# Performance work log

Hardware: AMD Instinct MI355X
Metric: run time of the kernel (lower is better)

## Reference

```python
import math
import jax, jax.numpy as jnp
from jax import lax

D_MODEL = 2048
BATCH = 1
SEQ = 16384
DEPTH = 1
DEC_BATCH = 16
DEC_SEQ = 16
PAST_LEN = 1024

CHUNK = 64
Q_BLOCK = 128
N_HEADS_A = 16
HEAD_DIM_A = 128
IDX_HEADS = 16
IDX_DIM = 64
TOPK_MAX = 256
REL_BUCKETS = 32
REL_MAX_DIST = 128
N_HEADS_B = 16
QK_NOPE_DIM = 128
ROPE_DIM = 64
V_DIM_B = 128
Q_LORA = 512
KV_LORA = 256
ROPE_THETA = 10000.0
MLA_SCALE = (QK_NOPE_DIM + ROPE_DIM) ** -0.5
A_SCALE = HEAD_DIM_A ** -0.5
D_FF = 4 * D_MODEL
EPS = 1e-6
NEG_INF = -1e30
COL_SIZES = (N_HEADS_A * HEAD_DIM_A, N_HEADS_A * HEAD_DIM_A, N_HEADS_A * HEAD_DIM_A,
             IDX_HEADS * IDX_DIM, IDX_DIM, IDX_HEADS,
             Q_LORA, KV_LORA, ROPE_DIM,
             D_MODEL, D_MODEL)
IN_COLS = sum(COL_SIZES)


def rmsnorm(x, g):
    xf = x.astype(jnp.float32)
    y = xf * lax.rsqrt(jnp.mean(xf * xf, axis=-1, keepdims=True) + EPS)
    return (y * g.astype(jnp.float32)).astype(x.dtype)


def split_cols(z):
    outs, off = [], 0
    for n in COL_SIZES:
        outs.append(z[..., off:off + n])
        off += n
    return outs


def rope(x, pos):
    half = ROPE_DIM // 2
    inv_freq = jnp.power(ROPE_THETA, -jnp.arange(half, dtype=jnp.float32) / half)
    ang = pos.astype(jnp.float32)[:, None] * inv_freq[None, :]
    shp = (ang.shape[0],) + (1,) * (x.ndim - 3) + (half,)
    cos = jnp.cos(ang).reshape(shp)
    sin = jnp.sin(ang).reshape(shp)
    x1 = x[..., :half].astype(jnp.float32)
    x2 = x[..., half:].astype(jnp.float32)
    return jnp.concatenate([x1 * cos - x2 * sin, x1 * sin + x2 * cos], axis=-1).astype(x.dtype)


def t5_bucket(rel):
    nb = REL_BUCKETS // 2
    ret = (rel > 0).astype(jnp.int32) * nb
    n = jnp.abs(rel)
    max_exact = nb // 2
    large = max_exact + (jnp.log(jnp.maximum(n, 1).astype(jnp.float32) / max_exact)
                         / math.log(REL_MAX_DIST / max_exact) * (nb - max_exact)).astype(jnp.int32)
    large = jnp.minimum(large, nb - 1)
    return ret + jnp.where(n < max_exact, n, large)


def dsa_attend(q, ix_q, ix_w, qpos, k_all, v_all, ixk_all, kpos, rel_table, topk):
    dots = jnp.einsum('bthd,bsd->bths', ix_q, ixk_all)
    score = jnp.einsum('bths,bth->bts', jax.nn.relu(dots), ix_w).astype(jnp.float32)
    admissible = (kpos[None, :] // CHUNK) <= (qpos[:, None] // CHUNK)
    score = jnp.where(admissible[None], score, NEG_INF)
    top_val, top_idx = lax.top_k(score, topk)
    valid = top_val > 0.5 * NEG_INF
    take = jax.vmap(lambda rows, idx: rows[idx])
    k_sel = take(k_all, top_idx)
    v_sel = take(v_all, top_idx)
    logits = jnp.einsum('bthd,btkhd->bhtk', q, k_sel).astype(jnp.float32) * A_SCALE
    rel = kpos[top_idx] - qpos[None, :, None]
    bias = jnp.moveaxis(rel_table[t5_bucket(rel)], -1, 1).astype(jnp.float32)
    logits = jnp.where(valid[:, None], logits + bias, NEG_INF)
    p = jax.nn.softmax(logits, axis=-1).astype(v_sel.dtype)
    out = jnp.einsum('bhtk,btkhd->bthd', p, v_sel)
    return out.reshape(out.shape[0], out.shape[1], -1)


def mla_attend(q_nope, q_rope, qpos, k_nope, k_rope, v, kpos):
    logits = (jnp.einsum('bthd,bshd->bhts', q_nope, k_nope)
              + jnp.einsum('bthr,bsr->bhts', q_rope, k_rope)).astype(jnp.float32) * MLA_SCALE
    visible = (kpos[None, :] // CHUNK) <= (qpos[:, None] // CHUNK)
    logits = jnp.where(visible[None, None], logits, NEG_INF)
    p = jax.nn.softmax(logits, axis=-1).astype(v.dtype)
    out = jnp.einsum('bhts,bshd->bthd', p, v)
    return out.reshape(out.shape[0], out.shape[1], -1)


def to_blocks(a):
    b, l = a.shape[0], a.shape[1]
    return a.reshape((b, l // Q_BLOCK, Q_BLOCK) + a.shape[2:]).swapaxes(0, 1)


def from_blocks(a):
    nb, b, q = a.shape[0], a.shape[1], a.shape[2]
    return a.swapaxes(0, 1).reshape((b, nb * q) + a.shape[3:])


def trunk_layer(x, past, rel_table, norm_mix_g, w_in, q_lora_g, w_uq, kv_lora_g, w_uk, w_uv,
                w_out, norm_ffn_g, w_ff_up, w_ff_down, topk, blocked):
    b, l, _ = x.shape
    p_len = 0 if past is None else past[0].shape[1]
    qpos = p_len + jnp.arange(l, dtype=jnp.int32)
    kpos = jnp.arange(p_len + l, dtype=jnp.int32)

    h = rmsnorm(x, norm_mix_g)
    z = h @ w_in
    a_q, a_k, a_v, ix_q, ix_k, ix_w, cq, ckv, kr, gate_a, gate_b = split_cols(z)
    a_q = a_q.reshape(b, l, N_HEADS_A, HEAD_DIM_A)
    a_k = a_k.reshape(b, l, N_HEADS_A, HEAD_DIM_A)
    a_v = a_v.reshape(b, l, N_HEADS_A, HEAD_DIM_A)
    ix_q = ix_q.reshape(b, l, IDX_HEADS, IDX_DIM)
    ix_w = ix_w * (IDX_HEADS ** -0.5)

    c_q = rmsnorm(cq, q_lora_g)
    qb = jnp.einsum('blc,chd->blhd', c_q, w_uq)
    qb_nope = qb[..., :QK_NOPE_DIM]
    qb_rope = rope(qb[..., QK_NOPE_DIM:], qpos)
    c_kv = rmsnorm(ckv, kv_lora_g)
    k_rope_new = rope(kr, qpos)

    new_state = (a_k, a_v, ix_k, c_kv, k_rope_new)
    if past is None:
        keys = new_state
    else:
        keys = tuple(jnp.concatenate([pr, nw.astype(pr.dtype)], axis=1) for pr, nw in zip(past, new_state))
    k_all, v_all, ixk_all, ckv_all, kr_all = keys
    kb_nope = jnp.einsum('bsc,chd->bshd', ckv_all, w_uk)
    vb = jnp.einsum('bsc,chd->bshd', ckv_all, w_uv)

    if blocked:
        def block_fn(args):
            aq, iq, iw, qp, bqn, bqr = args
            return (dsa_attend(aq, iq, iw, qp, k_all, v_all, ixk_all, kpos, rel_table, topk),
                    mla_attend(bqn, bqr, qp, kb_nope, kr_all, vb, kpos))
        xs = (to_blocks(a_q), to_blocks(ix_q), to_blocks(ix_w), qpos.reshape(-1, Q_BLOCK),
              to_blocks(qb_nope), to_blocks(qb_rope))
        oa_blk, ob_blk = lax.map(block_fn, xs)
        o_a = from_blocks(oa_blk)
        o_b = from_blocks(ob_blk)
    else:
        o_a = dsa_attend(a_q, ix_q, ix_w, qpos, k_all, v_all, ixk_all, kpos, rel_table, topk)
        o_b = mla_attend(qb_nope, qb_rope, qpos, kb_nope, kr_all, vb, kpos)

    mix = jax.nn.sigmoid(gate_a) * o_a + jax.nn.sigmoid(gate_b) * o_b
    x = x + mix @ w_out
    h2 = rmsnorm(x, norm_ffn_g)
    x = x + jnp.square(jax.nn.relu(h2 @ w_ff_up)) @ w_ff_down
    return x, new_state


def setup_inputs(seed: int = 0) -> dict:
    key = jax.random.key(seed)
    ks = jax.random.split(key, 24)
    f32 = jnp.float32
    nrm = lambda k, shp, s=1.0: jax.random.normal(k, shp, f32) * s
    return {
        "x_prompt": nrm(ks[0], (BATCH, SEQ, D_MODEL)),
        "x_sample": nrm(ks[1], (DEC_BATCH, DEC_SEQ, D_MODEL)),
        "cache_a_k": nrm(ks[2], (DEPTH, DEC_BATCH, PAST_LEN, N_HEADS_A, HEAD_DIM_A)),
        "cache_a_v": nrm(ks[3], (DEPTH, DEC_BATCH, PAST_LEN, N_HEADS_A, HEAD_DIM_A)),
        "cache_a_idx_k": nrm(ks[4], (DEPTH, DEC_BATCH, PAST_LEN, IDX_DIM)),
        "cache_b_ckv": nrm(ks[5], (DEPTH, DEC_BATCH, PAST_LEN, KV_LORA)),
        "cache_b_krope": nrm(ks[6], (DEPTH, DEC_BATCH, PAST_LEN, ROPE_DIM)),
        "rel_bias_table": nrm(ks[7], (REL_BUCKETS, N_HEADS_A), 0.5),
        "norm_mix_g": 1.0 + nrm(ks[8], (DEPTH, D_MODEL), 0.05),
        "w_in": nrm(ks[9], (DEPTH, D_MODEL, IN_COLS), D_MODEL ** -0.5),
        "q_lora_g": 1.0 + nrm(ks[10], (DEPTH, Q_LORA), 0.05),
        "w_uq": nrm(ks[11], (DEPTH, Q_LORA, N_HEADS_B, QK_NOPE_DIM + ROPE_DIM), Q_LORA ** -0.5),
        "kv_lora_g": 1.0 + nrm(ks[12], (DEPTH, KV_LORA), 0.05),
        "w_uk": nrm(ks[13], (DEPTH, KV_LORA, N_HEADS_B, QK_NOPE_DIM), KV_LORA ** -0.5),
        "w_uv": nrm(ks[14], (DEPTH, KV_LORA, N_HEADS_B, V_DIM_B), KV_LORA ** -0.5),
        "w_out": nrm(ks[15], (DEPTH, D_MODEL, D_MODEL), D_MODEL ** -0.5),
        "norm_ffn_g": 1.0 + nrm(ks[16], (DEPTH, D_MODEL), 0.05),
        "w_ff_up": nrm(ks[17], (DEPTH, D_MODEL, D_FF), D_MODEL ** -0.5),
        "w_ff_down": nrm(ks[18], (DEPTH, D_FF, D_MODEL), D_FF ** -0.5),
        "final_norm_g": 1.0 + nrm(ks[19], (D_MODEL,), 0.05),
    }


def reference(x_prompt, x_sample, cache_a_k, cache_a_v, cache_a_idx_k, cache_b_ckv, cache_b_krope,
              rel_bias_table, norm_mix_g, w_in, q_lora_g, w_uq, kv_lora_g, w_uk, w_uv, w_out,
              norm_ffn_g, w_ff_up, w_ff_down, final_norm_g):
    topk_p = min(TOPK_MAX, x_prompt.shape[1] // 4)
    topk_s = min(TOPK_MAX, (cache_a_k.shape[2] + x_sample.shape[1]) // 4)
    hp, hs = x_prompt, x_sample
    st_p, st_s = [], []
    for l in range(DEPTH):
        params = (norm_mix_g[l], w_in[l], q_lora_g[l], w_uq[l], kv_lora_g[l], w_uk[l], w_uv[l],
                  w_out[l], norm_ffn_g[l], w_ff_up[l], w_ff_down[l])
        hp, sp = trunk_layer(hp, None, rel_bias_table, *params, topk=topk_p, blocked=True)
        past = (cache_a_k[l], cache_a_v[l], cache_a_idx_k[l], cache_b_ckv[l], cache_b_krope[l])
        hs, ss = trunk_layer(hs, past, rel_bias_table, *params, topk=topk_s, blocked=False)
        st_p.append(sp)
        st_s.append(ss)
    y_prompt = rmsnorm(hp, final_norm_g)
    y_sample = rmsnorm(hs, final_norm_g)
    a_k_p = jnp.stack([s[0] for s in st_p])
    a_v_p = jnp.stack([s[1] for s in st_p])
    a_idx_p = jnp.stack([s[2] for s in st_p])
    b_ckv_p = jnp.stack([s[3] for s in st_p])
    b_kr_p = jnp.stack([s[4] for s in st_p])
    a_k_s = jnp.stack([s[0] for s in st_s])
    a_v_s = jnp.stack([s[1] for s in st_s])
    a_idx_s = jnp.stack([s[2] for s in st_s])
    b_ckv_s = jnp.stack([s[3] for s in st_s])
    b_kr_s = jnp.stack([s[4] for s in st_s])
    return (y_prompt, y_sample, a_k_p, a_v_p, a_idx_p, b_ckv_p, b_kr_p, a_k_s, a_v_s, a_idx_s, b_ckv_s, b_kr_s)
```

## Files before the change

kernel.hip:

```cpp
#include <hip/hip_runtime.h>
#include <hip/hip_cooperative_groups.h>
#include <cstdio>
#include <cstdint>
namespace cg = cooperative_groups;

typedef unsigned short u16;
typedef __attribute__((ext_vector_type(8))) short bf16x8;
typedef __attribute__((ext_vector_type(4))) short bf16x4;
typedef __attribute__((ext_vector_type(4))) float f32x4;
typedef __attribute__((ext_vector_type(2))) float f32x2;
typedef __attribute__((ext_vector_type(2))) __bf16 bf16x2_t;
typedef __attribute__((ext_vector_type(4))) unsigned u32x4;
typedef __attribute__((ext_vector_type(2))) unsigned u32x2;

#define DI __device__ __forceinline__

constexpr int MP = 16384;
constexpr int MS = 256;
constexpr int MT = MP + MS;
constexpr int DM = 2048;
constexpr int INC = 12176;
constexpr int INP = 12288;
constexpr int SK = 1040;
constexpr int KROWS = MP + 16 * SK;
// ... 52 lines not shown
#pragma unroll
  for (int o = 32; o > 0; o >>= 1) v += __shfl_xor(v, o);
  return v;
}
DI int qpos_of(int t) { return t < MP ? t : 1024 + ((t - MP) & 15); }
DI int krow_of(int t) { return t < MP ? t : MP + ((t - MP) >> 4) * SK + 1024 + ((t - MP) & 15); }
DI float inv_freq(int i) { return exp2f(-(float)i * 0.41524101186092029f); }

DI void transpose_tile(const float* __restrict__ W, int K, int N, u16* __restrict__ Wt, int tile, float* s  ) {
  const int nkt = K >> 6;
  const int kt = tile % nkt, nt = tile / nkt;
  const int k0 = kt << 6, n0 = nt << 6;
  const int tid = otid() & 255;
  const int c = tid & 63, r0 = tid >> 6;
  __syncthreads();
#pragma unroll
  for (int i = 0; i < 16; ++i) {
    int r = i * 4 + r0;
    float v = (n0 + c < N) ? W[(size_t)(k0 + r) * N + n0 + c] : 0.f;
    s[r * 65 + c] = v;
  }
  __syncthreads();
  const int kp = (tid & 31) * 2, rr0 = tid >> 5;
#pragma unroll
  for (int i = 0; i < 8; ++i) {
    int rr = i * 8 + rr0;
    unsigned pk = cvtpk(s[kp * 65 + rr], s[(kp + 1) * 65 + rr]);
    *(unsigned*)(Wt + (size_t)(n0 + rr) * K + k0 + kp) = pk;
  }
}

DI void rms_row_2048(const float* __restrict__ x, const float* __restrict__ g, u16* __restrict__ out, int lane) {
  f32x4 v[8];
  float ss = 0.f;
#pragma unroll
  for (int i = 0; i < 8; ++i) {
    v[i] = *(const f32x4*)(x + i * 256 + lane * 4);
    ss += v[i][0] * v[i][0] + v[i][1] * v[i][1] + v[i][2] * v[i][2] + v[i][3] * v[i][3];
  }
  ss = wave_sum(ss);
  float r = rsqrtf(ss * (1.f / 2048.f) + 1e-6f);
#pragma unroll
  for (int i = 0; i < 8; ++i) {
    f32x4 gg = *(const f32x4*)(g + i * 256 + lane * 4);
    u32x2 o;
    o[0] = cvtpk(v[i][0] * r * gg[0], v[i][1] * r * gg[1]);
    o[1] = cvtpk(v[i][2] * r * gg[2], v[i][3] * r * gg[3]);
    *(u32x2*)(out + i * 256 + lane * 4) = o;
  }
}

enum { EPI_IN = 0, EPI_QB, EPI_BF16, EPI_VT, EPI_RES, EPI_RELU2, EPI_ACC, EPI_ATOM };
constexpr float QSC = 0.07216878364870322f * 1.4426950408889634f;
constexpr int LSTR = 72;
#ifndef PFA
#define PFA 8
#endif

template <int EPI>
DI void gemm_epilogue(const Params& p, f32x4 (&acc)[8][4], int m0, int n0, int wr, int wc, int fr, int fq, u16* Cb, int ldc) {
  const int cw = n0 + wc * 64;
#pragma clang loop unroll(full)
  for (int m = 0; m < 8; ++m) {
    const int rb = m0 + wr * 128 + m * 16 + fq * 4;
    if (EPI == EPI_QB) {
      const int within = cw % 192;
      if (within == 128) {
#pragma clang loop unroll(full)
        for (int n = 0; n < 2; ++n) {
          const int i = n * 16 + fr;
#pragma clang loop unroll(full)
          for (int j = 0; j < 4; ++j) {
            const int row = rb + j;
            const float cs = p.CS[(size_t)row * 32 + i], sn = p.SN[(size_t)row * 32 + i];
            float x1 = acc[m][n][j] * QSC, x2 = acc[m][n + 2][j] * QSC;
            p.QB[(size_t)row * 3072 + cw + i] = f2bf(x1 * cs - x2 * sn);
            p.QB[(size_t)row * 3072 + cw + i + 32] = f2bf(x1 * sn + x2 * cs);
          }
        }
        continue;
      }
    }
#pragma clang loop unroll(full)
    for (int n = 0; n < 4; ++n) {
      const int colt = cw + n * 16;
      const int col = colt + fr;
      if (EPI == EPI_IN) {
        if (colt >= 4096 && colt < 6144 && rb < MP) {
          u32x2 pk;
          pk[0] = cvtpk(acc[m][n][0], acc[m][n][1]);
          pk[1] = cvtpk(acc[m][n][2], acc[m][n][3]);
          *(u32x2*)(p.VAT + (size_t)(col - 4096) * MP + rb) = pk;
        }
      }
      if (EPI == EPI_VT) {
        u32x2 pk;
        pk[0] = cvtpk(acc[m][n][0], acc[m][n][1]);
        pk[1] = cvtpk(acc[m][n][2], acc[m][n][3]);
        u16* dst;
        if (rb < MP) dst = p.VBT_P + (size_t)col * MP + rb;
        else { int r2 = rb - MP; int b = r2 / SK; int s = r2 - b * SK; dst = p.VBT_S + ((size_t)b * 2048 + col) * VSS + s; }
        *(u32x2*)dst = pk;
        continue;
      }
#pragma clang loop unroll(full)
      for (int j = 0; j < 4; ++j) {
        const int row = rb + j;
        const float v = acc[m][n][j];
        if (EPI == EPI_IN) {
          if (colt < 2048) p.AQ[(size_t)row * 2048 + col] = f2bf(v * (0.08838834764831845f * 1.4426950408889634f));
          else if (colt < 4096) {
            int c = col - 2048;
            if (row < MP) { p.out[O_AKP + (size_t)row * 2048 + c] = v; p.KA[(size_t)row * 2048 + c] = f2bf(v); }
            else p.out[O_AKS + (size_t)(row - MP) * 2048 + c] = v;
          } else if (colt < 6144) {
            int c = col - 4096;
            if (row < MP) p.out[O_AVP + (size_t)row * 2048 + c] = v;
            else p.out[O_AVS + (size_t)(row - MP) * 2048 + c] = v;
          } else if (colt < 7168) p.IXQ[(size_t)row * 1024 + (col - 6144)] = f2bf(v);
          else if (colt < 7232) {
            int c = col - 7168;
            if (row < MP) p.out[O_IDXP + (size_t)row * 64 + c] = v; else p.out[O_IDXS + (size_t)(row - MP) * 64 + c] = v;
            p.IXK[(size_t)krow_of(row) * 64 + c] = f2bf(v);
          } else if (colt < 7248) p.IXW[(size_t)row * 16 + (col - 7232)] = v * 0.25f;
          else if (colt < 8080) p.out[O_Y + (size_t)row * ZRW + (col - 7248)] = v;
          else if (colt < 10128) p.GA[(size_t)row * 2048 + (col - 8080)] = f2bf(1.f / (1.f + __expf(-v)));
          else if (colt < INC) p.GB[(size_t)row * 2048 + (col - 10128)] = f2bf(1.f / (1.f + __expf(-v)));
        } else if (EPI == EPI_QB) {
          Cb[(size_t)row * ldc + col] = f2bf(v * QSC);
        } else if (EPI == EPI_BF16) {
          Cb[(size_t)row * ldc + col] = f2bf(v);
        } else if (EPI == EPI_RES) {
          float xv = row < MP ? p.x_p[(size_t)row * 2048 + col] : p.x_s[(size_t)(row - MP) * 2048 + col];
          p.out[O_Y + (size_t)row * 2048 + col] = xv + v;
        } else if (EPI == EPI_RELU2) {
          float r = fmaxf(v, 0.f);
          p.U[(size_t)row * DFF + col] = f2bf(r * r);
        } else if (EPI == EPI_ACC) {
          p.out[O_Y + (size_t)row * 2048 + col] += v;
        } else if (EPI == EPI_ATOM) {
          atomicAdd(&p.out[O_Y + (size_t)row * 2048 + col], v);
        }
      }
    }
  }
}

constexpr int GSTAGE = 512 * LSTR;
template <int EPI>
DI void gemm_tile(const Params& p, const u16* __restrict__ A, int lda, const u16* __restrict__ Bt, int ldb, int K, int m0, int n0,
                  char* smem, u16* Cb, int ldc) {
  u16* sbase = (u16*)smem;
  const int tid = otid(), lane = tid & 63, w = tid >> 6;
  const int wr = w >> 2, wc = w & 3, fr = lane & 15, fq = lane >> 4;
  f32x4 acc[8][4];
#pragma unroll
  for (int m = 0; m < 8; ++m)
#pragma unroll
    for (int n = 0; n < 4; ++n) acc[m][n] = (f32x4){0.f, 0.f, 0.f, 0.f};
  const int lr = tid >> 3, lk = (tid & 7) * 8;
  const u16* Ag = A + (size_t)(m0 + lr) * lda + lk;
  const u16* Bg = Bt + (size_t)(n0 + lr) * ldb + lk;
  const int nk = K >> 6;
  u32x4 ra[4], rb[4];
#define G_LOAD(T) { const int k_ = (T) << 6; _Pragma("unroll") for (int i = 0; i < 4; ++i) { \
    ra[i] = *(const u32x4*)(Ag + (size_t)(i * 64) * lda + k_); rb[i] = *(const u32x4*)(Bg + (size_t)(i * 64) * ldb + k_); } }
#define L_STORE(ST) { u16* dA_ = sbase + (ST) * GSTAGE + lr * LSTR + lk; u16* dB_ = dA_ + 256 * LSTR; _Pragma("unroll") for (int i = 0; i < 4; ++i) { \
    *(u32x4*)(dA_ + i * 64 * LSTR) = ra[i]; *(u32x4*)(dB_ + i * 64 * LSTR) = rb[i]; } }
  G_LOAD(0)
  L_STORE(0)
  G_LOAD(1)
#pragma unroll 1
  for (int kt = 0; kt < nk; ++kt) {
    __syncthreads();
    if (kt + 1 < nk) L_STORE((kt + 1) & 1)
    G_LOAD(min(kt + 2, nk - 1))
    const u16* cA = sbase + (kt & 1) * GSTAGE + (wr * 128 + fr) * LSTR + fq * 8;
    const u16* cB = sbase + (kt & 1) * GSTAGE + 256 * LSTR + (wc * 64 + fr) * LSTR + fq * 8;
#pragma unroll
    for (int ks = 0; ks < 2; ++ks) {
      bf16x8 bfr[4];
#pragma unroll
      for (int n = 0; n < 4; ++n) bfr[n] = *(const bf16x8*)(cB + n * 16 * LSTR + ks * 32);
#pragma unroll
      for (int mh = 0; mh < 2; ++mh) {
        bf16x8 af[4];
#pragma unroll
        for (int m = 0; m < 4; ++m) af[m] = *(const bf16x8*)(cA + (mh * 4 + m) * 16 * LSTR + ks * 32);
        __builtin_amdgcn_s_setprio(1);
#pragma unroll
        for (int m = 0; m < 4; ++m)
#pragma unroll
          for (int n = 0; n < 4; ++n)
            acc[mh * 4 + m][n] = __builtin_amdgcn_mfma_f32_16x16x32_bf16(af[m], bfr[n], acc[mh * 4 + m][n], 0, 0, 0);
        __builtin_amdgcn_s_setprio(0);
      }
    }
  }
#undef G_LOAD
#undef L_STORE
  gemm_epilogue<EPI>(p, acc, m0, n0, wr, wc, fr, fq, Cb, ldc);
}

template <int EPI>
DI void gemm_phase(const Params& p, const u16* A, int lda, const u16* Bt, int ldb, int K, int mtiles, int ntiles, char* smem, u16* Cb, int ldc,
                   int start, int stride) {
  const int total = mtiles * ntiles;
  const int GM = 8;
  for (int id = start; id < total; id += stride) {
    const int per = GM * ntiles;
    const int g = id / per, rem = id - g * per;
    const int fm = g * GM;
    const int gsz = min(GM, mtiles - fm);
    const int mt = fm + rem % gsz, nt = rem / gsz;
    gemm_tile<EPI>(p, A, lda, Bt, ldb, K, mt * 256, nt * 256, smem, Cb, ldc);
  }
}

DI void post_row(const Params& p, int t, int lane) {
  const float* zr = p.out + O_Y + (size_t)t * ZRW;
  {
    f32x4 a = *(const f32x4*)(zr + lane * 4), b = *(const f32x4*)(zr + 256 + lane * 4);
    float ss = a[0] * a[0] + a[1] * a[1] + a[2] * a[2] + a[3] * a[3] + b[0] * b[0] + b[1] * b[1] + b[2] * b[2] + b[3] * b[3];
    ss = wave_sum(ss);
    float r = rsqrtf(ss * (1.f / 512.f) + 1e-6f);
    f32x4 ga = *(const f32x4*)(p.g_q + lane * 4), gb = *(const f32x4*)(p.g_q + 256 + lane * 4);
    u32x2 o;
    o[0] = cvtpk(a[0] * r * ga[0], a[1] * r * ga[1]); o[1] = cvtpk(a[2] * r * ga[2], a[3] * r * ga[3]);
    *(u32x2*)(p.CQ + (size_t)t * 512 + lane * 4) = o;
    o[0] = cvtpk(b[0] * r * gb[0], b[1] * r * gb[1]); o[1] = cvtpk(b[2] * r * gb[2], b[3] * r * gb[3]);
    *(u32x2*)(p.CQ + (size_t)t * 512 + 256 + lane * 4) = o;
  }
  const int kr_row = krow_of(t);
  {
    f32x4 a = *(const f32x4*)(zr + 512 + lane * 4);
    float ss = a[0] * a[0] + a[1] * a[1] + a[2] * a[2] + a[3] * a[3];
    ss = wave_sum(ss);
    float r = rsqrtf(ss * (1.f / 256.f) + 1e-6f);
    f32x4 g = *(const f32x4*)(p.g_kv + lane * 4);
    f32x4 o = {a[0] * r * g[0], a[1] * r * g[1], a[2] * r * g[2], a[3] * r * g[3]};
    float* od = t < MP ? p.out + O_CKVP + (size_t)t * 256 : p.out + O_CKVS + (size_t)(t - MP) * 256;
    *(f32x4*)(od + lane * 4) = o;
    u32x2 ob; ob[0] = cvtpk(o[0], o[1]); ob[1] = cvtpk(o[2], o[3]);
    *(u32x2*)(p.CKV + (size_t)kr_row * 256 + lane * 4) = ob;
  }
  if (lane < 32) {
    float x1 = zr[768 + lane], x2 = zr[768 + 32 + lane];
    float ang = (float)qpos_of(t) * inv_freq(lane);
    float cs = cosf(ang), sn = sinf(ang);
    p.CS[(size_t)t * 32 + lane] = cs; p.SN[(size_t)t * 32 + lane] = sn;
    float o1 = x1 * cs - x2 * sn, o2 = x1 * sn + x2 * cs;
    float* od = t < MP ? p.out + O_KRP + (size_t)t * 64 : p.out + O_KRS + (size_t)(t - MP) * 64;
    od[lane] = o1; od[lane + 32] = o2;
    p.KR[(size_t)kr_row * 64 + lane] = f2bf(o1);
    p.KR[(size_t)kr_row * 64 + lane + 32] = f2bf(o2);
  }
}

template <int CTRL> DI float dpp_add(float v) {
// ... 113 lines not shown
        const u16* kp = ixk + (size_t)(kt * 16 + fr) * 64 + fq * 8;
        b0[g] = *(const bf16x8*)kp; b1[g] = *(const bf16x8*)(kp + 32);
      }
      float pt[NQ][8];
#pragma unroll
      for (int g = 0; g < 8; ++g) {
#pragma unroll
        for (int qi = 0; qi < NQ; ++qi) {
          f32x4 c = {0.f, 0.f, 0.f, 0.f};
          c = __builtin_amdgcn_mfma_f32_16x16x32_bf16(a0[qi], b0[g], c, 0, 0, 0);
          c = __builtin_amdgcn_mfma_f32_16x16x32_bf16(a1[qi], b1[g], c, 0, 0, 0);
          pt[qi][g] = fmaxf(c[0], 0.f) * wv[qi][0] + fmaxf(c[1], 0.f) * wv[qi][1] + fmaxf(c[2], 0.f) * wv[qi][2] + fmaxf(c[3], 0.f) * wv[qi][3];
        }
      }
#pragma unroll
      for (int g = 0; g < 8; g += 2) {
        const int kt = kt0 + (g + (lane >> 5)) * 4;
        const bool st = (lane & 16) == 0 && kt < ntile;
#pragma unroll
        for (int qi = 0; qi < NQ; ++qi) {
          auto r32 = __builtin_amdgcn_permlane32_swap(__float_as_uint(pt[qi][g]), __float_as_uint(pt[qi][g + 1]), false, false);
          float s2 = __uint_as_float(r32[0]) + __uint_as_float(r32[1]);
          auto r16 = __builtin_amdgcn_permlane16_swap(__float_as_uint(s2), __float_as_uint(s2), false, false);
          float sv = __uint_as_float(r16[0]) + __uint_as_float(r16[1]);
          if (st) {
            unsigned u = fkey(sv);
            if (qi == 0) { sc[kt * 16 + fr] = u; atomicAdd(&hist[u >> 21], 1); }
            else if (qi == 1) scr1[kt * 16 + fr] = u;
            else if (qi == 2) scr2[kt * 16 + fr] = u;
            else scr3[kt * 16 + fr] = u;
          }
        }
      }
    }
  }
  radix_select(sc, hist, misc, n, sel, tid, lane, w);
#pragma unroll 1
  for (int qi = 1; qi < NQ; ++qi) {
    const unsigned* scr = qi == 1 ? scr1 : (qi == 2 ? scr2 : scr3);
    __syncthreads();
    *(int4*)&hist[tid * 8] = make_int4(0, 0, 0, 0);
    *(int4*)&hist[tid * 8 + 4] = make_int4(0, 0, 0, 0);
    __syncthreads();
    for (int i = tid * 4; i < n; i += 256 * 4) {
      const u32x4 u4 = *(const u32x4*)(scr + i);
      *(u32x4*)(sc + i) = u4;
#pragma unroll
      for (int e = 0; e < 4; ++e) atomicAdd(&hist[u4[e] >> 21], 1);
    }
    radix_select(sc, hist, misc, n, sel + qi * 256, tid, lane, w);
  }
}

constexpr int KSTR = 200;
constexpr int VSTR = 72;

template <int MODE>
DI void attn_item(const Params& p, int item, char* smem, u16* gdst) {
  constexpr int NKS = MODE == 0 ? 6 : 4;
  constexpr int ASTAGE = 64 * KSTR + 128 * VSTR;
  u16* sbase = (u16*)smem;
  float* sBias = (float*)(sbase + 2 * ASTAGE);
  const int tid = otid(), lane = tid & 63, w = tid >> 6, fr = lane & 15, fq = lane >> 4;
  int h, q0, nq, krow0, nkeys, ntiles, myt, b = 0, qpos0;
  const u16* vt; size_t vstride;
  const bool sample = item >= 1024;
  if (!sample) {
    const int i = 63 - (item >> 4);
    h = item & 15; q0 = i * 256; nq = 256; krow0 = 0; nkeys = q0 + 256; ntiles = 4 * i + 4; qpos0 = q0;
    vt = (MODE == 0 ? p.VBT_P : p.VAT) + (size_t)h * 128 * MP; vstride = MP;
    myt = ntiles - 3 + (w >> 1);
  } else {
    const int j = item - 1024; b = j >> 4;
    h = j & 15; q0 = MP + b * 16; nq = 16; krow0 = MP + b * SK; nkeys = SK; ntiles = 17; qpos0 = 1024;
    vt = p.VBT_S + ((size_t)b * 2048 + h * 128) * VSS; vstride = VSS;
    myt = ntiles;
  }
  const int wq0 = w * 32;
  const bool active = wq0 < nq;
  __syncthreads();
  if (MODE == 1) {
    for (int i = tid; i < 257; i += NTHREADS) {
      int rel = i - 128;
      int ret = rel > 0 ? 16 : 0;
      int n = rel < 0 ? -rel : rel;
      float lf = logf((float)max(n, 1) / 8.0f) / 2.772588722239781f * 8.0f;
      int large = min(8 + (int)lf, 15);
      int bk = ret + (n < 8 ? n : large);
      sBias[i] = (p.rel[bk * 16 + h] - p.rel[15 * 16 + h]) * 1.4426950408889634f;
    }
  }
  bf16x8 qf[2][NKS];
  int qrow[2];
#pragma unroll
  for (int qt = 0; qt < 2; ++qt) {
    const int qr = min(wq0 + qt * 16 + fr, nq - 1);
    qrow[qt] = qr;
    const u16* qp = (MODE == 0) ? p.QB + (size_t)(q0 + qr) * 3072 + h * 192 + fq * 8 : p.AQ + (size_t)(q0 + qr) * 2048 + h * 128 + fq * 8;
#pragma unroll
    for (int ks = 0; ks < NKS; ++ks) qf[qt][ks] = *(const bf16x8*)(qp + ks * 32);
  }
  f32x4 o[2][8];
#pragma unroll
  for (int qt = 0; qt < 2; ++qt)
#pragma unroll
    for (int dt = 0; dt < 8; ++dt) o[qt][dt] = (f32x4){0.f, 0.f, 0.f, 0.f};
  float mrow[2] = {-1e30f, -1e30f}, lrow[2] = {0.f, 0.f};
  const float SC = (MODE == 0 ? 0.07216878364870322f : 0.08838834764831845f) * 1.4426950408889634f;

  unsigned long long mqn[2] = {0ull, 0ull};
  if (MODE == 1) {
#pragma unroll
    for (int qt = 0; qt < 2; ++qt) mqn[qt] = p.SEL[(size_t)(q0 + qrow[qt]) * 256];
  }
  constexpr int NKL = MODE == 0 ? 3 : 2;
  const bool direct = (MODE == 1) && sample;
  u32x4 rk[NKL], rv[2];
#define KV_LOAD(JT) { const size_t kr0_ = (size_t)(krow0 + (JT) * 64); const u16* kb_ = (MODE == 0 ? p.KB : p.KA) + (kr0_ + (tid >> 4)) * 2048 + h * 128 + (tid & 15) * 8; \
    _Pragma("unroll") for (int i = 0; i < 2; ++i) rk[i] = *(const u32x4*)(kb_ + (size_t)i * 32 * 2048); \
    if (MODE == 0) rk[NKL - 1] = *(const u32x4*)(p.KR + (kr0_ + (tid >> 3)) * 64 + (tid & 7) * 8); \
    const u16* vp_ = vt + (size_t)(tid >> 3) * vstride + (JT) * 64 + (tid & 7) * 8; \
    _Pragma("unroll") for (int i = 0; i < 2; ++i) rv[i] = *(const u32x4*)(vp_ + (size_t)i * 64 * vstride); }
#define KV_STORE(ST) { u16* sk_ = sbase + (ST) * ASTAGE; u16* dk_ = sk_ + (tid >> 4) * KSTR + (tid & 15) * 8; \
    _Pragma("unroll") for (int i = 0; i < 2; ++i) *(u32x4*)(dk_ + i * 32 * KSTR) = rk[i]; \
    if (MODE == 0) *(u32x4*)(sk_ + (tid >> 3) * KSTR + 128 + (tid & 7) * 8) = rk[NKL - 1]; \
    u16* dv_ = sk_ + 64 * KSTR + (tid >> 3) * VSTR + (tid & 7) * 8; \
    _Pragma("unroll") for (int i = 0; i < 2; ++i) *(u32x4*)(dv_ + i * 64 * VSTR) = rv[i]; }
  if (!direct) {
    KV_LOAD(0)
    KV_STORE(0)
    KV_LOAD(min(1, ntiles - 1))
  }
  for (int jt = 0; jt < ntiles; ++jt) {
    const int key0 = jt * 64;
    u16* sK = sbase + (jt & 1) * ASTAGE;
    u16* sV = sK + 64 * KSTR;
    unsigned long long mq[2] = {mqn[0], mqn[1]};
    if (MODE == 1) {
      const int jn = min(jt + 1, ntiles - 1);
#pragma unroll
      for (int qt = 0; qt < 2; ++qt) mqn[qt] = p.SEL[(size_t)(q0 + qrow[qt]) * 256 + jn];
    }
    __syncthreads();
    if (!direct) {
      if (jt + 1 < ntiles) KV_STORE((jt + 1) & 1)
      KV_LOAD(min(jt + 2, ntiles - 1))
    } else {
#pragma unroll 2
      for (int i = 0; i < 4; ++i) {
        const int c = tid + i * NTHREADS;
        const int key = c >> 5, part = c & 31;
        const int s = key0 + key;
        const int sc_ = min(s, SK - 1);
        const size_t o1 = sc_ < 1024 ? ((size_t)b * 1024 + sc_) * 2048 : ((size_t)b * 16 + (sc_ - 1024)) * 2048;
        const float* kp = (sc_ < 1024 ? p.c_ak : p.out + O_AKS) + o1 + h * 128 + part * 4;
        const float* vp = (sc_ < 1024 ? p.c_av : p.out + O_AVS) + o1 + h * 128 + part * 4;
        f32x4 kv = *(const f32x4*)kp, vv = *(const f32x4*)vp;
        u32x2 kk; kk[0] = cvtpk(kv[0], kv[1]); kk[1] = cvtpk(kv[2], kv[3]);
        *(u32x2*)(sK + key * KSTR + part * 4) = kk;
        const bool ok = s < SK;
#pragma unroll
        for (int e = 0; e < 4; ++e) sV[(part * 4 + e) * VSTR + key] = ok ? f2bf(vv[e]) : (u16)0;
      }
      __syncthreads();
    }
    if (active && jt < myt) {
      f32x4 s[2][4];
#pragma unroll
      for (int qt = 0; qt < 2; ++qt)
#pragma unroll
        for (int kt = 0; kt < 4; ++kt) s[qt][kt] = (f32x4){0.f, 0.f, 0.f, 0.f};
      __builtin_amdgcn_s_setprio(1);
#pragma unroll
      for (int kt = 0; kt < 4; ++kt) {
#pragma unroll
        for (int ks = 0; ks < NKS; ++ks) {
          bf16x8 kf = *(const bf16x8*)(sK + (kt * 16 + fr) * KSTR + ks * 32 + fq * 8);
          s[0][kt] = __builtin_amdgcn_mfma_f32_16x16x32_bf16(kf, qf[0][ks], s[0][kt], 0, 0, 0);
          s[1][kt] = __builtin_amdgcn_mfma_f32_16x16x32_bf16(kf, qf[1][ks], s[1][kt], 0, 0, 0);
        }
      }
      __builtin_amdgcn_s_setprio(0);
      unsigned mlo[2] = {0u, 0u}, mhi[2] = {0u, 0u};
      if (MODE == 0) {
        if (key0 + 64 > nkeys) {
#pragma unroll
          for (int kt = 0; kt < 4; ++kt)
#pragma unroll
            for (int j = 0; j < 4; ++j)
              if (key0 + kt * 16 + fq * 4 + j >= nkeys) { s[0][kt][j] = -1e30f; s[1][kt][j] = -1e30f; }
        }
      } else {
        const bool far = (key0 + 63) - (qpos0 + wq0) <= -128;
        if (!far) {
#pragma unroll
          for (int qt = 0; qt < 2; ++qt) {
            const int rb = key0 + fq * 4 - (qpos0 + qrow[qt]) + 128;
#pragma unroll
            for (int kt = 0; kt < 4; ++kt)
#pragma unroll
              for (int j = 0; j < 4; ++j) {
                int r = min(max(rb + kt * 16 + j, 0), 256);
                s[qt][kt][j] += sBias[r];
              }
          }
        }
#pragma unroll
        for (int qt = 0; qt < 2; ++qt) {
          const unsigned long long mm = mq[qt] >> (fq * 4);
          mlo[qt] = (unsigned)mm; mhi[qt] = (unsigned)(mm >> 32);
        }
      }
      bf16x8 pf[2][2];
#pragma unroll
      for (int qt = 0; qt < 2; ++qt) {
        float mx = -1e30f;
#pragma unroll
        for (int kt = 0; kt < 4; ++kt)
#pragma unroll
          for (int j = 0; j < 4; ++j) mx = fmaxf(mx, s[qt][kt][j]);
        mx = fmaxf(mx, __shfl_xor(mx, 16));
        mx = fmaxf(mx, __shfl_xor(mx, 32));
        const float mn = fmaxf(mrow[qt], mx);
        const float alpha = exp2f(mrow[qt] - mn);
        mrow[qt] = mn;
        float rs = 0.f;
#pragma unroll
        for (int kt = 0; kt < 4; ++kt)
#pragma unroll
          for (int j = 0; j < 4; ++j) {
            float pv = exp2f(s[qt][kt][j] - mn);
            if (MODE == 1) {
              const int keep = __builtin_amdgcn_sbfe((int)(kt < 2 ? mlo[qt] : mhi[qt]), (kt & 1) * 16 + j, 1);
              pv = __int_as_float(__float_as_int(pv) & keep);
            }
            s[qt][kt][j] = pv; rs += pv;
          }
        rs += __shfl_xor(rs, 16);
        rs += __shfl_xor(rs, 32);
        lrow[qt] = lrow[qt] * alpha + rs;
        if (__ballot(alpha != 1.f) != 0ull) {
#pragma unroll
          for (int dt = 0; dt < 8; ++dt) o[qt][dt] *= alpha;
        }
#pragma unroll
        for (int s2 = 0; s2 < 2; ++s2) {
          u32x4 pk;
          pk[0] = cvtpk(s[qt][2 * s2][0], s[qt][2 * s2][1]);
          pk[1] = cvtpk(s[qt][2 * s2][2], s[qt][2 * s2][3]);
          pk[2] = cvtpk(s[qt][2 * s2 + 1][0], s[qt][2 * s2 + 1][1]);
          pk[3] = cvtpk(s[qt][2 * s2 + 1][2], s[qt][2 * s2 + 1][3]);
          pf[qt][s2] = __builtin_bit_cast(bf16x8, pk);
        }
      }
      __builtin_amdgcn_s_setprio(1);
#pragma unroll
      for (int dt = 0; dt < 8; ++dt) {
#pragma unroll
        for (int s2 = 0; s2 < 2; ++s2) {
          const u16* vp = sV + (dt * 16 + fr) * VSTR + fq * 4;
          u32x2 v0 = *(const u32x2*)(vp + (2 * s2) * 16);
          u32x2 v1 = *(const u32x2*)(vp + (2 * s2 + 1) * 16);
          u32x4 vv = {v0[0], v0[1], v1[0], v1[1]};
          bf16x8 vf = __builtin_bit_cast(bf16x8, vv);
          o[0][dt] = __builtin_amdgcn_mfma_f32_16x16x32_bf16(vf, pf[0][s2], o[0][dt], 0, 0, 0);
          o[1][dt] = __builtin_amdgcn_mfma_f32_16x16x32_bf16(vf, pf[1][s2], o[1][dt], 0, 0, 0);
        }
      }
      __builtin_amdgcn_s_setprio(0);
    }
  }
  if (active) {
#pragma unroll
    for (int qt = 0; qt < 2; ++qt) {
      const int qr = wq0 + qt * 16 + fr;
      if (qr < nq) {
        const float inv = 1.f / lrow[qt];
        const size_t row = (size_t)(q0 + qr);
#pragma unroll
        for (int dt = 0; dt < 8; ++dt) {
          const size_t off = row * 2048 + h * 128 + dt * 16 + fq * 4;
          u32x2 ga = *(const u32x2*)(p.GA + off);
          u32x2 r;
          if (MODE == 0) {
// ... 95 lines not shown
  {
    const int gt = bid * NTHREADS + tid, ngt = nb * NTHREADS;
    for (int i = gt; i < MS * 2048 / 4; i += ngt)
      *(f32x4*)(p.out + O_Y + (size_t)MP * 2048 + (size_t)i * 4) = *(const f32x4*)(p.x_s + (size_t)i * 4);
    for (int i = gt; i < 16 * 2048 * 6; i += ngt) {
      int r = i / 6, c = i - r * 6;
      *(u32x4*)(p.VBT_S + (size_t)r * VSS + SK + c * 8) = (u32x4){0u, 0u, 0u, 0u};
    }
    const int nqb = (MT / 256) * 12, nkb = (KROWS / 256) * 8;
    const int total = nqb + 2 * nkb;
    for (int id = bid; id < total; id += nb) {
      if (id < nqb) gemm_phase<EPI_QB>(p, p.CQ, 512, p.WT_UQ, 512, 512, MT / 256, 12, smem, p.QB, 3072, id, 1 << 30);
      else if (id < nqb + nkb) gemm_phase<EPI_BF16>(p, p.CKV, 256, p.WT_UK, 256, 256, KROWS / 256, 8, smem, p.KB, 2048, id - nqb, 1 << 30);
      else gemm_phase<EPI_VT>(p, p.CKV, 256, p.WT_UV, 256, 256, KROWS / 256, 8, smem, nullptr, 0, id - nqb - nkb, 1 << 30);
    }
  }
  }
#endif
  grid.sync();
#if PH & (1 << 5)
  { IDS
  {
    const int total = 1024 + 256;
    for (int rep = 0; rep < NREP(5); ++rep) {
      u16* gdst = (rep + 1 < NREP(5)) ? (u16*)(p.out + O_Y) : p.GB;
      for (int r = 0;; ++r) {
        int id = (r & 1) ? r * nb + (nb - 1 - bid) : r * nb + bid;
        if (r * nb >= total) break;
        if (id < total) attn_item<0>(p, id, smem, gdst);
      }
    }
  }
  }
#endif
  grid.sync();
#if PH & (1 << 6)
  { IDS
  gemm_phase<EPI_RES>(p, p.GB, 2048, p.WT_OUT, 2048, 2048, MT / 256 - 1, 8, smem, nullptr, 0, bid, nb);
  for (int id = bid; id < 128; id += nb) {
    const int nt = id & 7, kc = id >> 3;
    gemm_tile<EPI_ATOM>(p, p.GB + kc * 128, 2048, p.WT_OUT + kc * 128, 2048, 128, (MT / 256 - 1) * 256, nt * 256, smem, nullptr, 0);
  }
  }
#endif
  grid.sync();
#if PH & (1 << 7)
  { IDS
  for (int r = gw; r < MT; r += ngw) rms_row_2048(p.out + O_Y + (size_t)r * 2048, p.g_ffn, p.H2 + (size_t)r * 2048, lane);
  }
#endif
  grid.sync();
#if PH & (1 << 8)
  { IDS
  gemm_phase<EPI_RELU2>(p, p.H2, 2048, p.WT_UP, 2048, 2048, MT / 256, 32, smem, nullptr, 0, bid, nb);
  }
#endif
  grid.sync();
#if PH & (1 << 9)
  { IDS
  gemm_phase<EPI_ACC>(p, p.U, DFF, p.WT_DOWN, DFF, DFF, MT / 256 - 1, 8, smem, nullptr, 0, bid, nb);
  for (int id = bid; id < 256; id += nb) {
    const int nt = id & 7, kc = id >> 3;
    gemm_tile<EPI_ATOM>(p, p.U + kc * 256, DFF, p.WT_DOWN + kc * 256, DFF, 256, (MT / 256 - 1) * 256, nt * 256, smem, nullptr, 0);
  }
  }
#endif
  grid.sync();
#if PH & (1 << 10)
  { IDS
  for (int r = gw; r < MT; r += ngw) {
    float* x = p.out + O_Y + (size_t)r * 2048;
    f32x4 v[8];
    float ss = 0.f;
#pragma unroll
    for (int i = 0; i < 8; ++i) {
      v[i] = *(const f32x4*)(x + i * 256 + lane * 4);
      ss += v[i][0] * v[i][0] + v[i][1] * v[i][1] + v[i][2] * v[i][2] + v[i][3] * v[i][3];
    }
    ss = wave_sum(ss);
    float rr = rsqrtf(ss * (1.f / 2048.f) + 1e-6f);
#pragma unroll
    for (int i = 0; i < 8; ++i) {
      f32x4 gg = *(const f32x4*)(p.g_fin + i * 256 + lane * 4);
      f32x4 o = {v[i][0] * rr * gg[0], v[i][1] * rr * gg[1], v[i][2] * rr * gg[2], v[i][3] * rr * gg[3]};
      *(f32x4*)(x + i * 256 + lane * 4) = o;
    }
  }
  }
#endif
}

extern "C" void kernel_launch(void* const* d_in, const int* in_sizes, int n_in, void* d_out, int out_size, void* d_ws, size_t ws_size,
                              hipStream_t stream) {
  static int grid_blocks = 0;
  if (!grid_blocks) {
    int dev = 0, cus = 0, per_cu = 0;
    hipGetDevice(&dev);
    hipDeviceGetAttribute(&cus, hipDeviceAttributeMultiprocessorCount, dev);
    if (hipFuncSetAttribute((const void*)fwd_megakernel, hipFuncAttributeMaxDynamicSharedMemorySize, LDS_BYTES) != hipSuccess)
      fprintf(stderr, "kernel_launch: hipFuncSetAttribute failed\n");
    hipOccupancyMaxActiveBlocksPerMultiprocessor(&per_cu, (const void*)fwd_megakernel, NTHREADS, LDS_BYTES);
    if (per_cu < 1) per_cu = 1;
    if (per_cu > 1) per_cu = 1;
    grid_blocks = cus * per_cu;
  }
  Params p{};
  const float* const* in = (const float* const*)d_in;
// ... 49 lines not shown
```

Before: 9.112 ms.

## Swizzle LDS tiles, swap MFMA operands for vector epilogues, XCD-aware tile order

```diff
diff --git a/kernel.hip b/kernel.hip
--- a/kernel.hip
+++ b/kernel.hip
@@ -128,94 +128,132 @@
 
 enum { EPI_IN = 0, EPI_QB, EPI_BF16, EPI_VT, EPI_RES, EPI_RELU2, EPI_ACC, EPI_ATOM };
 constexpr float QSC = 0.07216878364870322f * 1.4426950408889634f;
-constexpr int LSTR = 72;
+constexpr int LSTR = 64;
 #ifndef PFA
 #define PFA 8
 #endif
+
+template <int EPI> struct EpiSwap { static constexpr bool v = (EPI != EPI_VT); };
+
+DI u32x2 pack4(f32x4 v) { u32x2 r; r[0] = cvtpk(v[0], v[1]); r[1] = cvtpk(v[2], v[3]); return r; }
+DI float sigm(float v) { return 1.f / (1.f + __expf(-v)); }
 
 template <int EPI>
 DI void gemm_epilogue(const Params& p, f32x4 (&acc)[8][4], int m0, int n0, int wr, int wc, int fr, int fq, u16* Cb, int ldc) {
   const int cw = n0 + wc * 64;
-#pragma clang loop unroll(full)
-  for (int m = 0; m < 8; ++m) {
-    const int rb = m0 + wr * 128 + m * 16 + fq * 4;
-    if (EPI == EPI_QB) {
-      const int within = cw % 192;
-      if (within == 128) {
-#pragma clang loop unroll(full)
-        for (int n = 0; n < 2; ++n) {
-          const int i = n * 16 + fr;
-#pragma clang loop unroll(full)
-          for (int j = 0; j < 4; ++j) {
-            const int row = rb + j;
-            const float cs = p.CS[(size_t)row * 32 + i], sn = p.SN[(size_t)row * 32 + i];
-            float x1 = acc[m][n][j] * QSC, x2 = acc[m][n + 2][j] * QSC;
-            p.QB[(size_t)row * 3072 + cw + i] = f2bf(x1 * cs - x2 * sn);
-            p.QB[(size_t)row * 3072 + cw + i + 32] = f2bf(x1 * sn + x2 * cs);
-          }
-        }
-        continue;
-      }
-    }
-#pragma clang loop unroll(full)
-    for (int n = 0; n < 4; ++n) {
-      const int colt = cw + n * 16;
-      const int col = colt + fr;
-      if (EPI == EPI_IN) {
-        if (colt >= 4096 && colt < 6144 && rb < MP) {
-          u32x2 pk;
-          pk[0] = cvtpk(acc[m][n][0], acc[m][n][1]);
-          pk[1] = cvtpk(acc[m][n][2], acc[m][n][3]);
-          *(u32x2*)(p.VAT + (size_t)(col - 4096) * MP + rb) = pk;
-        }
-      }
-      if (EPI == EPI_VT) {
-        u32x2 pk;
-        pk[0] = cvtpk(acc[m][n][0], acc[m][n][1]);
-        pk[1] = cvtpk(acc[m][n][2], acc[m][n][3]);
+  if (EPI == EPI_VT) {
+#pragma clang loop unroll(full)
+    for (int m = 0; m < 8; ++m) {
+      const int rb = m0 + wr * 128 + m * 16 + fq * 4;
+#pragma clang loop unroll(full)
+      for (int n = 0; n < 4; ++n) {
+        const int col = cw + n * 16 + fr;
         u16* dst;
         if (rb < MP) dst = p.VBT_P + (size_t)col * MP + rb;
         else { int r2 = rb - MP; int b = r2 / SK; int s = r2 - b * SK; dst = p.VBT_S + ((size_t)b * 2048 + col) * VSS + s; }
-        *(u32x2*)dst = pk;
-        continue;
-      }
-#pragma clang loop unroll(full)
-      for (int j = 0; j < 4; ++j) {
-        const int row = rb + j;
-        const float v = acc[m][n][j];
-        if (EPI == EPI_IN) {
-          if (colt < 2048) p.AQ[(size_t)row * 2048 + col] = f2bf(v * (0.08838834764831845f * 1.4426950408889634f));
-          else if (colt < 4096) {
-            int c = col - 2048;
-            if (row < MP) { p.out[O_AKP + (size_t)row * 2048 + c] = v; p.KA[(size_t)row * 2048 + c] = f2bf(v); }
-            else p.out[O_AKS + (size_t)(row - MP) * 2048 + c] = v;
-          } else if (colt < 6144) {
-            int c = col - 4096;
-            if (row < MP) p.out[O_AVP + (size_t)row * 2048 + c] = v;
-            else p.out[O_AVS + (size_t)(row - MP) * 2048 + c] = v;
-          } else if (colt < 7168) p.IXQ[(size_t)row * 1024 + (col - 6144)] = f2bf(v);
-          else if (colt < 7232) {
-            int c = col - 7168;
-            if (row < MP) p.out[O_IDXP + (size_t)row * 64 + c] = v; else p.out[O_IDXS + (size_t)(row - MP) * 64 + c] = v;
-            p.IXK[(size_t)krow_of(row) * 64 + c] = f2bf(v);
-          } else if (colt < 7248) p.IXW[(size_t)row * 16 + (col - 7232)] = v * 0.25f;
-          else if (colt < 8080) p.out[O_Y + (size_t)row * ZRW + (col - 7248)] = v;
-          else if (colt < 10128) p.GA[(size_t)row * 2048 + (col - 8080)] = f2bf(1.f / (1.f + __expf(-v)));
-          else if (colt < INC) p.GB[(size_t)row * 2048 + (col - 10128)] = f2bf(1.f / (1.f + __expf(-v)));
-        } else if (EPI == EPI_QB) {
-          Cb[(size_t)row * ldc + col] = f2bf(v * QSC);
+        *(u32x2*)dst = pack4(acc[m][n]);
+      }
+    }
+    return;
+  }
+  const int rbase = m0 + wr * 128 + fr;
+  const int c4 = fq * 4;
+  if (EPI == EPI_QB) {
+    if (cw % 192 == 128) {
+#pragma clang loop unroll(full)
+      for (int m = 0; m < 8; ++m) {
+        const int row = rbase + m * 16;
+#pragma clang loop unroll(full)
+        for (int n = 0; n < 2; ++n) {
+          const int i0 = n * 16 + c4;
+          const f32x4 cs = *(const f32x4*)(p.CS + (size_t)row * 32 + i0), sn = *(const f32x4*)(p.SN + (size_t)row * 32 + i0);
+          const f32x4 x1 = acc[m][n] * QSC, x2 = acc[m][n + 2] * QSC;
+          *(u32x2*)(p.QB + (size_t)row * 3072 + cw + i0) = pack4(x1 * cs - x2 * sn);
+          *(u32x2*)(p.QB + (size_t)row * 3072 + cw + i0 + 32) = pack4(x1 * sn + x2 * cs);
+        }
+      }
+      return;
+    }
+  }
+#pragma clang loop unroll(full)
+  for (int n = 0; n < 4; ++n) {
+    const int colt = cw + n * 16;
+    const int col = colt + c4;
+    if (EPI == EPI_IN) {
+      const bool smp = m0 >= MP;
+      if (colt < 2048) {
+#pragma clang loop unroll(full)
+        for (int m = 0; m < 8; ++m) *(u32x2*)(p.AQ + (size_t)(rbase + m * 16) * 2048 + col) = pack4(acc[m][n] * (0.08838834764831845f * 1.4426950408889634f));
+      } else if (colt < 4096) {
+        const int c = col - 2048;
+#pragma clang loop unroll(full)
+        for (int m = 0; m < 8; ++m) {
+          const int row = rbase + m * 16;
+          if (!smp) { *(f32x4*)(p.out + O_AKP + (size_t)row * 2048 + c) = acc[m][n]; *(u32x2*)(p.KA + (size_t)row * 2048 + c) = pack4(acc[m][n]); }
+          else *(f32x4*)(p.out + O_AKS + (size_t)(row - MP) * 2048 + c) = acc[m][n];
+        }
+      } else if (colt < 6144) {
+        const int c = col - 4096;
+#pragma clang loop unroll(full)
+        for (int m = 0; m < 8; ++m) {
+          const int row = rbase + m * 16;
+          if (!smp) {
+            *(f32x4*)(p.out + O_AVP + (size_t)row * 2048 + c) = acc[m][n];
+#pragma clang loop unroll(full)
+            for (int j = 0; j < 4; ++j) p.VAT[(size_t)(c + j) * MP + row] = f2bf(acc[m][n][j]);
+          } else *(f32x4*)(p.out + O_AVS + (size_t)(row - MP) * 2048 + c) = acc[m][n];
+        }
+      } else if (colt < 7168) {
+#pragma clang loop unroll(full)
+        for (int m = 0; m < 8; ++m) *(u32x2*)(p.IXQ + (size_t)(rbase + m * 16) * 1024 + (col - 6144)) = pack4(acc[m][n]);
+      } else if (colt < 7232) {
+        const int c = col - 7168;
+#pragma clang loop unroll(full)
+        for (int m = 0; m < 8; ++m) {
+          const int row = rbase + m * 16;
+          if (!smp) *(f32x4*)(p.out + O_IDXP + (size_t)row * 64 + c) = acc[m][n];
+          else *(f32x4*)(p.out + O_IDXS + (size_t)(row - MP) * 64 + c) = acc[m][n];
+          *(u32x2*)(p.IXK + (size_t)krow_of(row) * 64 + c) = pack4(acc[m][n]);
+        }
+      } else if (colt < 7248) {
+#pragma clang loop unroll(full)
+        for (int m = 0; m < 8; ++m) *(f32x4*)(p.IXW + (size_t)(rbase + m * 16) * 16 + (col - 7232)) = acc[m][n] * 0.25f;
+      } else if (colt < 8080) {
+#pragma clang loop unroll(full)
+        for (int m = 0; m < 8; ++m) *(f32x4*)(p.out + O_Y + (size_t)(rbase + m * 16) * ZRW + (col - 7248)) = acc[m][n];
+      } else if (colt < INC) {
+        u16* G = colt < 10128 ? p.GA : p.GB;
+        const int c = colt < 10128 ? col - 8080 : col - 10128;
+#pragma clang loop unroll(full)
+        for (int m = 0; m < 8; ++m) {
+          f32x4 v = acc[m][n];
+          f32x4 g = {sigm(v[0]), sigm(v[1]), sigm(v[2]), sigm(v[3])};
+          *(u32x2*)(G + (size_t)(rbase + m * 16) * 2048 + c) = pack4(g);
+        }
+      }
+    } else {
+#pragma clang loop unroll(full)
+      for (int m = 0; m < 8; ++m) {
+        const int row = rbase + m * 16;
+        const f32x4 v = acc[m][n];
+        if (EPI == EPI_QB) {
+          *(u32x2*)(Cb + (size_t)row * ldc + col) = pack4(v * QSC);
         } else if (EPI == EPI_BF16) {
-          Cb[(size_t)row * ldc + col] = f2bf(v);
+          *(u32x2*)(Cb + (size_t)row * ldc + col) = pack4(v);
         } else if (EPI == EPI_RES) {
-          float xv = row < MP ? p.x_p[(size_t)row * 2048 + col] : p.x_s[(size_t)(row - MP) * 2048 + col];
-          p.out[O_Y + (size_t)row * 2048 + col] = xv + v;
+          const f32x4 xv = row < MP ? *(const f32x4*)(p.x_p + (size_t)row * 2048 + col) : *(const f32x4*)(p.x_s + (size_t)(row - MP) * 2048 + col);
+          *(f32x4*)(p.out + O_Y + (size_t)row * 2048 + col) = xv + v;
+          if ((m & 3) == 3) __builtin_amdgcn_sched_barrier(0);
         } else if (EPI == EPI_RELU2) {
-          float r = fmaxf(v, 0.f);
-          p.U[(size_t)row * DFF + col] = f2bf(r * r);
+          f32x4 r = {fmaxf(v[0], 0.f), fmaxf(v[1], 0.f), fmaxf(v[2], 0.f), fmaxf(v[3], 0.f)};
+          *(u32x2*)(p.U + (size_t)row * DFF + col) = pack4(r * r);
         } else if (EPI == EPI_ACC) {
-          p.out[O_Y + (size_t)row * 2048 + col] += v;
+          float* d = p.out + O_Y + (size_t)row * 2048 + col;
+          *(f32x4*)d = *(const f32x4*)d + v;
+          if ((m & 3) == 3) __builtin_amdgcn_sched_barrier(0);
         } else if (EPI == EPI_ATOM) {
-          atomicAdd(&p.out[O_Y + (size_t)row * 2048 + col], v);
+#pragma clang loop unroll(full)
+          for (int j = 0; j < 4; ++j) atomicAdd(p.out + O_Y + (size_t)row * 2048 + col + j, v[j]);
         }
       }
     }
@@ -235,13 +273,15 @@
 #pragma unroll
     for (int n = 0; n < 4; ++n) acc[m][n] = (f32x4){0.f, 0.f, 0.f, 0.f};
   const int lr = tid >> 3, lk = (tid & 7) * 8;
+  const int lkw = ((tid & 7) ^ ((lr >> 1) & 7)) * 8;
+  const int fsw = (fr >> 1) & 7, fo0 = (fq ^ fsw) * 8, fo1 = ((4 + fq) ^ fsw) * 8;
   const u16* Ag = A + (size_t)(m0 + lr) * lda + lk;
   const u16* Bg = Bt + (size_t)(n0 + lr) * ldb + lk;
   const int nk = K >> 6;
   u32x4 ra[4], rb[4];
 #define G_LOAD(T) { const int k_ = (T) << 6; _Pragma("unroll") for (int i = 0; i < 4; ++i) { \
     ra[i] = *(const u32x4*)(Ag + (size_t)(i * 64) * lda + k_); rb[i] = *(const u32x4*)(Bg + (size_t)(i * 64) * ldb + k_); } }
-#define L_STORE(ST) { u16* dA_ = sbase + (ST) * GSTAGE + lr * LSTR + lk; u16* dB_ = dA_ + 256 * LSTR; _Pragma("unroll") for (int i = 0; i < 4; ++i) { \
+#define L_STORE(ST) { u16* dA_ = sbase + (ST) * GSTAGE + lr * LSTR + lkw; u16* dB_ = dA_ + 256 * LSTR; _Pragma("unroll") for (int i = 0; i < 4; ++i) { \
     *(u32x4*)(dA_ + i * 64 * LSTR) = ra[i]; *(u32x4*)(dB_ + i * 64 * LSTR) = rb[i]; } }
   G_LOAD(0)
   L_STORE(0)
@@ -251,24 +291,25 @@
     __syncthreads();
     if (kt + 1 < nk) L_STORE((kt + 1) & 1)
     G_LOAD(min(kt + 2, nk - 1))
-    const u16* cA = sbase + (kt & 1) * GSTAGE + (wr * 128 + fr) * LSTR + fq * 8;
-    const u16* cB = sbase + (kt & 1) * GSTAGE + 256 * LSTR + (wc * 64 + fr) * LSTR + fq * 8;
+    const u16* cA = sbase + (kt & 1) * GSTAGE + (wr * 128 + fr) * LSTR;
+    const u16* cB = sbase + (kt & 1) * GSTAGE + 256 * LSTR + (wc * 64 + fr) * LSTR;
 #pragma unroll
     for (int ks = 0; ks < 2; ++ks) {
       bf16x8 bfr[4];
 #pragma unroll
-      for (int n = 0; n < 4; ++n) bfr[n] = *(const bf16x8*)(cB + n * 16 * LSTR + ks * 32);
+      for (int n = 0; n < 4; ++n) bfr[n] = *(const bf16x8*)(cB + n * 16 * LSTR + (ks ? fo1 : fo0));
 #pragma unroll
       for (int mh = 0; mh < 2; ++mh) {
         bf16x8 af[4];
 #pragma unroll
-        for (int m = 0; m < 4; ++m) af[m] = *(const bf16x8*)(cA + (mh * 4 + m) * 16 * LSTR + ks * 32);
+        for (int m = 0; m < 4; ++m) af[m] = *(const bf16x8*)(cA + (mh * 4 + m) * 16 * LSTR + (ks ? fo1 : fo0));
         __builtin_amdgcn_s_setprio(1);
 #pragma unroll
         for (int m = 0; m < 4; ++m)
 #pragma unroll
           for (int n = 0; n < 4; ++n)
-            acc[mh * 4 + m][n] = __builtin_amdgcn_mfma_f32_16x16x32_bf16(af[m], bfr[n], acc[mh * 4 + m][n], 0, 0, 0);
+            acc[mh * 4 + m][n] = EpiSwap<EPI>::v ? __builtin_amdgcn_mfma_f32_16x16x32_bf16(bfr[n], af[m], acc[mh * 4 + m][n], 0, 0, 0)
+                                                 : __builtin_amdgcn_mfma_f32_16x16x32_bf16(af[m], bfr[n], acc[mh * 4 + m][n], 0, 0, 0);
         __builtin_amdgcn_s_setprio(0);
       }
     }
@@ -281,6 +322,16 @@
 template <int EPI>
 DI void gemm_phase(const Params& p, const u16* A, int lda, const u16* Bt, int ldb, int K, int mtiles, int ntiles, char* smem, u16* Cb, int ldc,
                    int start, int stride) {
+  if (stride == 256) {
+    const int gm = (mtiles + 3) >> 2, gn = (ntiles + 7) >> 3, nsg = gm * gn;
+    const int xcd = start & 7, li = start >> 3;
+    for (int sg = xcd; sg < nsg; sg += 8) {
+      const int gni = sg / gm, gmi = sg - gni * gm;
+      const int mt = gmi * 4 + (li & 3), nt = gni * 8 + (li >> 2);
+      if (mt < mtiles && nt < ntiles) gemm_tile<EPI>(p, A, lda, Bt, ldb, K, mt * 256, nt * 256, smem, Cb, ldc);
+    }
+    return;
+  }
   const int total = mtiles * ntiles;
   const int GM = 8;
   for (int id = start; id < total; id += stride) {
@@ -500,7 +551,7 @@
   }
 }
 
-constexpr int KSTR = 200;
+constexpr int KSTR = 192;
 constexpr int VSTR = 72;
 
 template <int MODE>
@@ -510,6 +561,7 @@
   u16* sbase = (u16*)smem;
   float* sBias = (float*)(sbase + 2 * ASTAGE);
   const int tid = otid(), lane = tid & 63, w = tid >> 6, fr = lane & 15, fq = lane >> 4;
+  const int ksw = (fr >> 1) & 7, ko0 = (fq ^ ksw) * 8, ko1 = ((4 + fq) ^ ksw) * 8;
   int h, q0, nq, krow0, nkeys, ntiles, myt, b = 0, qpos0;
   const u16* vt; size_t vstride;
   const bool sample = item >= 1024;
@@ -569,9 +621,9 @@
     if (MODE == 0) rk[NKL - 1] = *(const u32x4*)(p.KR + (kr0_ + (tid >> 3)) * 64 + (tid & 7) * 8); \
     const u16* vp_ = vt + (size_t)(tid >> 3) * vstride + (JT) * 64 + (tid & 7) * 8; \
     _Pragma("unroll") for (int i = 0; i < 2; ++i) rv[i] = *(const u32x4*)(vp_ + (size_t)i * 64 * vstride); }
-#define KV_STORE(ST) { u16* sk_ = sbase + (ST) * ASTAGE; u16* dk_ = sk_ + (tid >> 4) * KSTR + (tid & 15) * 8; \
+#define KV_STORE(ST) { u16* sk_ = sbase + (ST) * ASTAGE; u16* dk_ = sk_ + (tid >> 4) * KSTR + ((tid & 15) ^ ((tid >> 5) & 7)) * 8; \
     _Pragma("unroll") for (int i = 0; i < 2; ++i) *(u32x4*)(dk_ + i * 32 * KSTR) = rk[i]; \
-    if (MODE == 0) *(u32x4*)(sk_ + (tid >> 3) * KSTR + 128 + (tid & 7) * 8) = rk[NKL - 1]; \
+    if (MODE == 0) *(u32x4*)(sk_ + (tid >> 3) * KSTR + 128 + ((tid & 7) ^ ((tid >> 4) & 7)) * 8) = rk[NKL - 1]; \
     u16* dv_ = sk_ + 64 * KSTR + (tid >> 3) * VSTR + (tid & 7) * 8; \
     _Pragma("unroll") for (int i = 0; i < 2; ++i) *(u32x4*)(dv_ + i * 64 * VSTR) = rv[i]; }
   if (!direct) {
@@ -605,7 +657,7 @@
         const float* vp = (sc_ < 1024 ? p.c_av : p.out + O_AVS) + o1 + h * 128 + part * 4;
         f32x4 kv = *(const f32x4*)kp, vv = *(const f32x4*)vp;
         u32x2 kk; kk[0] = cvtpk(kv[0], kv[1]); kk[1] = cvtpk(kv[2], kv[3]);
-        *(u32x2*)(sK + key * KSTR + part * 4) = kk;
+        *(u32x2*)(sK + key * KSTR + (((part >> 1) ^ ((key >> 1) & 7)) * 8) + (part & 1) * 4) = kk;
         const bool ok = s < SK;
 #pragma unroll
         for (int e = 0; e < 4; ++e) sV[(part * 4 + e) * VSTR + key] = ok ? f2bf(vv[e]) : (u16)0;
@@ -623,7 +675,7 @@
       for (int kt = 0; kt < 4; ++kt) {
 #pragma unroll
         for (int ks = 0; ks < NKS; ++ks) {
-          bf16x8 kf = *(const bf16x8*)(sK + (kt * 16 + fr) * KSTR + ks * 32 + fq * 8);
+          bf16x8 kf = *(const bf16x8*)(sK + (kt * 16 + fr) * KSTR + (ks >> 1) * 64 + ((ks & 1) ? ko1 : ko0));
           s[0][kt] = __builtin_amdgcn_mfma_f32_16x16x32_bf16(kf, qf[0][ks], s[0][kt], 0, 0, 0);
           s[1][kt] = __builtin_amdgcn_mfma_f32_16x16x32_bf16(kf, qf[1][ks], s[1][kt], 0, 0, 0);
         }
@@ -670,14 +722,14 @@
         mx = fmaxf(mx, __shfl_xor(mx, 16));
         mx = fmaxf(mx, __shfl_xor(mx, 32));
         const float mn = fmaxf(mrow[qt], mx);
-        const float alpha = exp2f(mrow[qt] - mn);
+        const float alpha = __builtin_amdgcn_exp2f(mrow[qt] - mn);
         mrow[qt] = mn;
         float rs = 0.f;
 #pragma unroll
         for (int kt = 0; kt < 4; ++kt)
 #pragma unroll
           for (int j = 0; j < 4; ++j) {
-            float pv = exp2f(s[qt][kt][j] - mn);
+            float pv = __builtin_amdgcn_exp2f(s[qt][kt][j] - mn);
             if (MODE == 1) {
               const int keep = __builtin_amdgcn_sbfe((int)(kt < 2 ? mlo[qt] : mhi[qt]), (kt & 1) * 16 + j, 1);
               pv = __int_as_float(__float_as_int(pv) & keep);
@@ -879,7 +931,7 @@
   grid.sync();
 #if PH & (1 << 8)
   { IDS
-  gemm_phase<EPI_RELU2>(p, p.H2, 2048, p.WT_UP, 2048, 2048, MT / 256, 32, smem, nullptr, 0, bid, nb);
+  for (int rep = 0; rep < NREP(8); ++rep) gemm_phase<EPI_RELU2>(p, p.H2, 2048, p.WT_UP, 2048, 2048, MT / 256, 32, smem, nullptr, 0, bid, nb);
   }
 #endif
   grid.sync();
```

Measured after the change: 8.439 ms. 1.08x faster.
